# Kernel tuning notes

Hardware: AMD Instinct MI355X
Metric: run time of the kernel (lower is better)

The kernel has to match this reference:

```python
import jax
import jax.numpy as jnp
from jax import lax

D_MODEL = 2048
BATCH = 2
SEQ = 4096
DEPTH = 1
DEC_BATCH = 32
DEC_SEQ = 4
PAST_LEN = 8192
PAGE_SIZE = 128

N_HEADS_A = 16
HEAD_DIM_A = 64
KV_GROUPS_A = 2
CMP_BLOCK = 32
CMP_STRIDE = 16
CMP_HIDDEN = 256
SLC_BLOCK = 64
N_SELECT = 16
WINDOW = 512
N_HEADS_B = 8
HEAD_DIM_B = 128
IDX_HEADS = 16
IDX_DIM = 64
DSA_TOPK = 256
MEM_TOKENS = 256
MEM_HEADS = 4
MEM_HEAD_DIM = 128
D_FF = 5632
CONV_WIDTH = 3
ROPE_THETA = 500000.0
ROT_FRACTION = 4
Q_BLOCK = 128
EPS = 1e-6

KV_A = KV_GROUPS_A * HEAD_DIM_A
CMP_PER_SLC = SLC_BLOCK // CMP_STRIDE
DSA_ROW = 2 * HEAD_DIM_B + IDX_DIM
IN_SIZES = (N_HEADS_A * HEAD_DIM_A, 6 * KV_A, 3 * N_HEADS_A, N_HEADS_B * HEAD_DIM_B, 2 * HEAD_DIM_B,
            IDX_HEADS * IDX_DIM, IDX_DIM, IDX_HEADS, 2 * D_MODEL)
IN_OFFSETS = tuple(sum(IN_SIZES[:i + 1]) for i in range(len(IN_SIZES) - 1))
D_IN = sum(IN_SIZES)


def rmsnorm(x, g):
    xf = x.astype(jnp.float32)
    y = xf * lax.rsqrt(jnp.mean(xf * xf, axis=-1, keepdims=True) + EPS)
    return (y * g.astype(jnp.float32)).astype(x.dtype)


def rope_partial(x, pos):
    d = x.shape[-1]
    rot = d // ROT_FRACTION
    half = rot // 2
    inv = ROPE_THETA ** (-jnp.arange(half, dtype=jnp.float32) / half)
    ang = pos.astype(jnp.float32)[:, None] * inv[None, :]
    ang = ang.reshape((ang.shape[0],) + (1,) * (x.ndim - 3) + (half,))
    cos = jnp.cos(ang).astype(x.dtype)
    sin = jnp.sin(ang).astype(x.dtype)
    x1 = x[..., :half]
    x2 = x[..., half:rot]
    return jnp.concatenate([x1 * cos - x2 * sin, x2 * cos + x1 * sin, x[..., rot:]], axis=-1)


def masked_softmax(s, mask):
    s = jnp.where(mask, s, -jnp.inf)
    m = jnp.max(s, axis=-1, keepdims=True)
    m = jnp.where(jnp.isfinite(m), m, 0.0)
    e = jnp.exp(s - m)
    return e / jnp.maximum(jnp.sum(e, axis=-1, keepdims=True), 1e-30)


def pad_rows(a, n):
    return jnp.pad(a, [(0, 0), (0, n - a.shape[1])] + [(0, 0)] * (a.ndim - 2))


def gather_pages(pool, page_table):
    pages = pool[page_table]
    return pages.reshape((pages.shape[0], pages.shape[1] * pages.shape[2]) + pages.shape[3:])


def compress(raw, pe, w1, b1, w2):
    b, n, g, d = raw.shape
    nc = -(-n // CMP_STRIDE)
    ratio = CMP_BLOCK // CMP_STRIDE
    chunks = pad_rows(raw, (nc + ratio - 1) * CMP_STRIDE).reshape(b, nc + ratio - 1, CMP_STRIDE, g, d)
    blocks = jnp.concatenate([chunks[:, j:j + nc] for j in range(ratio)], axis=2) + pe[:, None, :]
    flat = jnp.swapaxes(blocks, 2, 3).reshape(b, nc, g, CMP_BLOCK * d)
    return jax.nn.gelu(flat @ w1 + b1) @ w2


def project(xn, w_in, pos):
    b, t, _ = xn.shape
    qa, kva, ga, qb, kvb, qi, ki, wi, gm = jnp.split(xn @ w_in, IN_OFFSETS, axis=-1)
    qa = qa.reshape(b, t, N_HEADS_A, HEAD_DIM_A)
    kva = kva.reshape(b, t, 6, KV_GROUPS_A, HEAD_DIM_A)
    kvb = kvb.reshape(b, t, 2, HEAD_DIM_B)
    gm = jax.nn.sigmoid(gm.reshape(b, t, 2, D_MODEL))
    return {
        'q_cmp': qa, 'q_rot': rope_partial(qa, pos),
        'k_cmp': kva[:, :, 0], 'v_cmp': kva[:, :, 1],
        'k_slc': rope_partial(kva[:, :, 2], pos), 'v_slc': kva[:, :, 3],
        'k_win': rope_partial(kva[:, :, 4], pos), 'v_win': kva[:, :, 5],
        'g_nsa': jax.nn.sigmoid(ga.reshape(b, t, 3, N_HEADS_A)),
        'q_b': rope_partial(qb.reshape(b, t, N_HEADS_B, HEAD_DIM_B), pos),
        'k_b': rope_partial(kvb[:, :, 0], pos), 'v_b': kvb[:, :, 1],
        'q_idx': rope_partial(qi.reshape(b, t, IDX_HEADS, IDX_DIM), pos),
        'k_idx': rope_partial(ki, pos), 'w_idx': wi,
        'g_a': gm[:, :, 0], 'g_b': gm[:, :, 1],
    }


def nsa_global(q_c, q_r, qpos, kc, vc, ks, vs):
    b, t, h, d = q_c.shape
    g = kc.shape[2]
    hpg = h // g
    nc = kc.shape[1]
    scale = d ** -0.5
    s = jnp.einsum('btghd,bngd->btghn', q_c.reshape(b, t, g, hpg, d), kc).astype(jnp.float32) * scale
    blk_last = jnp.arange(nc, dtype=jnp.int32) * CMP_STRIDE + (CMP_BLOCK - 1)
    p = masked_softmax(s, (blk_last[None, :] <= qpos[:, None])[None, :, None, None, :])
    o_cmp = jnp.einsum('btghn,bngd->btghd', p.astype(vc.dtype), vc)
    ns = ks.shape[1] // SLC_BLOCK
    imp = jnp.pad(p.sum(axis=3), ((0, 0), (0, 0), (0, 0), (0, ns * CMP_PER_SLC - nc)))
    imp = imp.reshape(b, t, g, ns, CMP_PER_SLC)
    score = imp.sum(-1) + jnp.pad(imp[..., -1], ((0, 0), (0, 0), (0, 0), (1, 0)))[..., :ns]
    blk = jnp.arange(ns, dtype=jnp.int32)[None, :]
    cur = (qpos // SLC_BLOCK)[:, None]
    visible = blk * SLC_BLOCK <= qpos[:, None]
    forced = (blk == 0) | (blk == cur) | (blk == cur - 1)
    score = jnp.where(forced[None, :, None, :], jnp.inf, jnp.where(visible[None, :, None, :], score, -jnp.inf))
    _, sel = lax.top_k(score, min(N_SELECT, ns))
    tok = (sel[..., None] * SLC_BLOCK + jnp.arange(SLC_BLOCK, dtype=jnp.int32)).reshape(b, t, g, -1)
    bi = jnp.arange(b)[:, None, None, None]
    gi = jnp.arange(g)[None, None, :, None]
    kg = ks[bi, tok, gi]
    vg = vs[bi, tok, gi]
    s2 = jnp.einsum('btghd,btgmd->btghm', q_r.reshape(b, t, g, hpg, d), kg).astype(jnp.float32) * scale
    p2 = masked_softmax(s2, (tok <= qpos[None, :, None, None])[:, :, :, None, :])
    o_slc = jnp.einsum('btghm,btgmd->btghd', p2.astype(vg.dtype), vg)
    return o_cmp.reshape(b, t, h, d), o_slc.reshape(b, t, h, d)


def window_attend(q, k, v, qpos, kpos):
    b, t, h, d = q.shape
    g = k.shape[2]
    s = jnp.einsum('btghd,bkgd->btghk', q.reshape(b, t, g, h // g, d), k).astype(jnp.float32) * d ** -0.5
    dist = qpos[:, None] - kpos[None, :]
    mask = (dist >= 0) & (dist < WINDOW) & (kpos >= 0)[None, :]
    p = masked_softmax(s, mask[None, :, None, None, :])
    return jnp.einsum('btghk,bkgd->btghd', p.astype(v.dtype), v).reshape(b, t, h, d)


def dsa_attend(q, q_idx, w_idx, qpos, k, v, k_idx, n_keep):
    b, t, h, d = q.shape
    n = k.shape[1]
    dots = jnp.einsum('bthd,bsd->bths', q_idx, k_idx).astype(jnp.float32) * IDX_DIM ** -0.5
    score = jnp.einsum('bth,bths->bts', w_idx.astype(jnp.float32) * IDX_HEADS ** -0.5, jax.nn.relu(dots))
    vis = jnp.arange(n, dtype=jnp.int32)[None, :] <= qpos[:, None]
    _, idx = lax.top_k(jnp.where(vis[None], score, -jnp.inf), n_keep)
    bi = jnp.arange(b)[:, None, None]
    kg = k[bi, idx]
    vg = v[bi, idx]
    s = jnp.einsum('bthd,btkd->bthk', q, kg).astype(jnp.float32) * d ** -0.5
    p = masked_softmax(s, (idx <= qpos[None, :, None])[:, :, None, :])
    return jnp.einsum('bthk,btkd->bthd', p.astype(vg.dtype), vg)


def nsa_combine(g, o_cmp, o_slc, o_win):
    return g[:, :, 0, :, None] * o_cmp + g[:, :, 1, :, None] * o_slc + g[:, :, 2, :, None] * o_win


def merge_branches(o_nsa, o_dsa, g_a, g_b, w_oa, w_ob, w_o):
    b, t = o_nsa.shape[:2]
    ya = o_nsa.reshape(b, t, -1) @ w_oa
    yb = o_dsa.reshape(b, t, -1) @ w_ob
    return (g_a * ya + g_b * yb) @ w_o


def mixer_prompt(xn, w_in, cmp_pe, cmp_w1, cmp_b1, cmp_w2, w_oa, w_ob, w_o):
    b, s, _ = xn.shape
    pos = jnp.arange(s, dtype=jnp.int32)
    p = project(xn, w_in, pos)
    kc = compress(p['k_cmp'], cmp_pe[0], cmp_w1[0], cmp_b1[0], cmp_w2[0])
    vc = compress(p['v_cmp'], cmp_pe[1], cmp_w1[1], cmp_b1[1], cmp_w2[1])
    n_rows = -(-s // SLC_BLOCK) * SLC_BLOCK
    ks = pad_rows(p['k_slc'], n_rows)
    vs = pad_rows(p['v_slc'], n_rows)
    nb = s // Q_BLOCK
    nback = -(-WINDOW // Q_BLOCK)

    def band(a):
        ap = jnp.pad(a, [(0, 0), (nback * Q_BLOCK, 0)] + [(0, 0)] * (a.ndim - 2))
        ap = ap.reshape((b, nb + nback, Q_BLOCK) + a.shape[2:])
        return jnp.moveaxis(jnp.concatenate([ap[:, j:j + nb] for j in range(nback + 1)], axis=2), 1, 0)

    kpos_p = jnp.arange(-nback * Q_BLOCK, s, dtype=jnp.int32).reshape(nb + nback, Q_BLOCK)
    kpos_band = jnp.concatenate([kpos_p[j:j + nb] for j in range(nback + 1)], axis=1)
    n_keep = min(DSA_TOPK, s // 4)

    def blocks(a):
        return jnp.moveaxis(a.reshape((b, nb, Q_BLOCK) + a.shape[2:]), 1, 0)

    def block_fn(xs):
        qc, qr, g, qb, qi, wi, kw, vw, qpos, kpos = xs
        o_cmp, o_slc = nsa_global(qc, qr, qpos, kc, vc, ks, vs)
        o_win = window_attend(qr, kw, vw, qpos, kpos)
        o_dsa = dsa_attend(qb, qi, wi, qpos, p['k_b'], p['v_b'], p['k_idx'], n_keep)
        return nsa_combine(g, o_cmp, o_slc, o_win), o_dsa

    xs = (blocks(p['q_cmp']), blocks(p['q_rot']), blocks(p['g_nsa']), blocks(p['q_b']), blocks(p['q_idx']),
          blocks(p['w_idx']), band(p['k_win']), band(p['v_win']), pos.reshape(nb, Q_BLOCK), kpos_band)
    o_nsa, o_dsa = lax.map(block_fn, xs)

    def unblock(a):
        return jnp.moveaxis(a, 0, 1).reshape((b, s) + a.shape[3:])

    y = merge_branches(unblock(o_nsa), unblock(o_dsa), p['g_a'], p['g_b'], w_oa, w_ob, w_o)
    nsa_rows = jnp.stack([p['k_cmp'], p['v_cmp'], p['k_slc'], p['v_slc']], axis=2)
    win_state = jnp.stack([p['k_win'], p['v_win']], axis=2)[:, -min(WINDOW, s):]
    dsa_rows = jnp.concatenate([p['k_b'], p['v_b'], p['k_idx']], axis=-1)
# ... rest of the reference not shown
```

## Files before the change

### kernel.hip

```cpp
#include <hip/hip_runtime.h>
#include <cstdio>
#include <cstdint>

#define DI __device__ __forceinline__
#define LAS __attribute__((address_space(3)))
typedef unsigned short bf16_t;
typedef short bf16x8 __attribute__((ext_vector_type(8)));
typedef float f32x4 __attribute__((ext_vector_type(4)));
typedef float f32x2 __attribute__((ext_vector_type(2)));
typedef unsigned u32x4 __attribute__((ext_vector_type(4)));
typedef unsigned u32x2 __attribute__((ext_vector_type(2)));

constexpr int DM = 2048, SEQ = 4096, TP = 8192, TS = 128, TT = 8320, MP = 8448;
constexpr int DIN = 8320, DINP = 8448, DFF = 5632, DFF2 = 11264;
constexpr int NPAGES = 64;
constexpr int C_QA = 0, C_KVA = 1024, C_GA = 1792, C_QB = 1840, C_KVB = 2864, C_QI = 3120, C_KI = 4144, C_WI = 4208, C_GM = 4224;
constexpr size_t O_YP = 0, O_YS = O_YP + (size_t)TP * DM, O_NSAP = O_YS + (size_t)TS * DM, O_NSAS = O_NSAP + (size_t)TP * 512, O_WINP = O_NSAS + (size_t)TS * 512,
                 O_WINS = O_WINP + (size_t)2 * 512 * 256, O_DSAP = O_WINS + (size_t)32 * 512 * 256, O_DSAS = O_DSAP + (size_t)TP * 320, O_MEMP = O_DSAS + (size_t)TS * 320,
                 O_CONVP = O_MEMP + (size_t)512 * 1024, O_CONVS = O_CONVP + (size_t)2 * 2 * DFF2, O_END = O_CONVS + (size_t)32 * 2 * DFF2;
static_assert(O_END == 29708288, "output size");
enum { I_XP = 0, I_XS, I_MEM, I_CNSA, I_SWIN, I_CDSA, I_CMEM, I_SCONV, I_PT, I_NG, I_WIN, I_PE, I_CW1, I_CB1, I_CW2, I_WOA, I_WOB, I_WO, I_WMQ, I_WMKV, I_WMO, I_WUP, I_CVW, I_CVB, I_WDN, I_FG, N_IN };

constexpr size_t al256(size_t x) { return (x + 255) & ~(size_t)255; }
constexpr size_t WS_CTL = 0, CTL_BYTES = 1u << 20;
// ... 296 lines not shown
    LDS_WAIT();
    const int c = lane & 7;
#pragma unroll
    for (int j = 0; j < 4; ++j) { const int n = (lane >> 3) + 8 * j; const LAS float* s = scr + (8 * c) * 33 + n;
        u32x4 o; o.x = cvt_pk_bf16(s[0 * 33], s[1 * 33]); o.y = cvt_pk_bf16(s[2 * 33], s[3 * 33]); o.z = cvt_pk_bf16(s[4 * 33], s[5 * 33]); o.w = cvt_pk_bf16(s[6 * 33], s[7 * 33]);
        *(u32x4*)(t.WT + (size_t)(t.n0 + n) * t.ldw + t.k0 + 8 * c) = o; }
    LDS_WAIT();
}
DI void rms_row_bf16(const float* xrow, const float* g, bf16_t* orow, int lane) {
    const f32x4* xr = (const f32x4*)xrow + lane; const f32x4* gr = (const f32x4*)g + lane;
    f32x4 v[8]; float s = 0.f;
#pragma unroll
    for (int j = 0; j < 8; ++j) { v[j] = xr[64 * j]; s += (v[j].x * v[j].x + v[j].y * v[j].y) + (v[j].z * v[j].z + v[j].w * v[j].w); }
    const float rstd = rsqrtf(wave_sum(s) * (1.f / 2048.f) + 1e-6f);
    u32x2* o8 = (u32x2*)orow + lane;
#pragma unroll
    for (int j = 0; j < 8; ++j) { const f32x4 gg = gr[64 * j]; o8[64 * j] = cvt4(v[j] * rstd * gg); }
}

constexpr int NT_IN = 32 * 260, NT_OA = 16 * 64, NT_O = 32 * 64, NT_MQ = 32 * 16, NT_MKV = 32 * 32, NT_MO = 8 * 64, NT_UP = 32 * 352, NT_DN = 88 * 64, NT_C1 = 32 * 8;
constexpr int N_PG = 32 * NPAGES, N_BP = 128, N_WC = 32 * 508;
constexpr int NT_ALL = NT_UP + NT_IN + NT_DN + NT_O + 2 * NT_OA + NT_MQ + NT_MKV + NT_MO + 2 * NT_C1;
constexpr int PI_REST = TT + 512 + 2 * N_PG + N_BP + N_WC;
DI TrItem tr_decode(const Args& a, int tix) {
    unsigned char* ws = a.ws; int r = tix; const float* W; bf16_t* WT; int K, N, ldw;
    if (r < NT_UP) { W = (const float*)a.in[I_WUP]; K = DM; N = DFF2; WT = (bf16_t*)(ws + WS_BT_UP); ldw = K; }
    else if ((r -= NT_UP) < NT_IN) { W = (const float*)a.in[I_WIN]; K = DM; N = DIN; WT = (bf16_t*)(ws + WS_BT_IN); ldw = K; }
    else if ((r -= NT_IN) < NT_DN) { W = (const float*)a.in[I_WDN]; K = DFF; N = DM; WT = (bf16_t*)(ws + WS_BT_DN); ldw = K; }
    else if ((r -= NT_DN) < NT_O) { W = (const float*)a.in[I_WO]; K = DM; N = DM; WT = (bf16_t*)(ws + WS_BT_O); ldw = K; }
    else if ((r -= NT_O) < NT_OA) { W = (const float*)a.in[I_WOA]; K = 1024; N = DM; WT = (bf16_t*)(ws + WS_BT_OA); ldw = 2048; }
    else if ((r -= NT_OA) < NT_OA) { W = (const float*)a.in[I_WOB]; K = 1024; N = DM; WT = (bf16_t*)(ws + WS_BT_OA) + 1024; ldw = 2048; }
    else if ((r -= NT_OA) < NT_MQ) { W = (const float*)a.in[I_WMQ]; K = DM; N = 512; WT = (bf16_t*)(ws + WS_BT_MQ); ldw = K; }
    else if ((r -= NT_MQ) < NT_MKV) { W = (const float*)a.in[I_WMKV]; K = DM; N = 1024; WT = (bf16_t*)(ws + WS_BT_MKV); ldw = K; }
    else if ((r -= NT_MKV) < NT_MO) { W = (const float*)a.in[I_WMO]; K = 512; N = DM; WT = (bf16_t*)(ws + WS_BT_MO); ldw = K; }
    else if ((r -= NT_MO) < NT_C1) { W = (const float*)a.in[I_CW1]; K = 2048; N = 256; WT = (bf16_t*)(ws + WS_BT_C1); ldw = K; }
    else { r -= NT_C1; W = (const float*)a.in[I_CW1] + (size_t)2048 * 256; K = 2048; N = 256; WT = (bf16_t*)(ws + WS_BT_C1) + (size_t)256 * 2048; ldw = K; }
    const int nblk = N / 32; TrItem t; t.W = W; t.WT = WT; t.N = N; t.ldw = ldw; t.k0 = 64 * (r / nblk); t.n0 = 32 * (r % nblk); return t;
}
DI void prologue_item(const Args& a, LAS float* scr, int lane, int it) {
    unsigned char* ws = a.ws; int r = it;
    if (r < TT) {
        const float* xrow = r < TP ? (const float*)a.in[I_XP] + (size_t)r * DM : (const float*)a.in[I_XS] + (size_t)(r - TP) * DM;
        rms_row_bf16(xrow, (const float*)a.in[I_NG], (bf16_t*)(ws + WS_XN) + (size_t)r * DM, lane); return; } r -= TT;
    if (r < 512) { rms_row_bf16((const float*)a.in[I_MEM] + (size_t)r * DM, (const float*)a.in[I_NG] + 2 * DM, (bf16_t*)(ws + WS_MEMN) + (size_t)r * DM, lane); return; } r -= 512;
    if (r < N_PG) {
        const int db = r >> 6, pj = r & 63; const int page = ((const int*)a.in[I_PT])[db * NPAGES + pj];
        const float* src = (const float*)a.in[I_CNSA] + (size_t)page * 128 * 512;
        bf16_t* dst = (bf16_t*)(ws + WS_KCRAW) + KCS_OFF;
        const int c = lane >> 5, g = (lane >> 4) & 1, d0 = (lane & 15) * 4;
        bf16_t* drow = dst + ((size_t)((db * 2 + c) * 2 + g) * 8192 + pj * 128) * 64 + d0;
#pragma unroll 16
        for (int s = 0; s < 128; ++s) { const f32x4 v = *(const f32x4*)(src + (size_t)s * 512 + lane * 4); *(u32x2*)(drow + (size_t)s * 64) = cvt4(v); }
        return; } r -= N_PG;
    if (r < N_PG) {
        const int db = r >> 6, pj = r & 63; const int page = ((const int*)a.in[I_PT])[db * NPAGES + pj];
        const float* src = (const float*)a.in[I_CDSA] + (size_t)page * 128 * 320 + 256;
        bf16_t* dst = (bf16_t*)(ws + WS_KIFS) + ((size_t)db * 513 + pj * 8) * 1024;
        const int sl = lane >> 4, d0 = (lane & 15) * 4;
#pragma unroll 16
        for (int i = 0; i < 32; ++i) { const int slot = 4 * i + sl; const f32x4 v = *(const f32x4*)(src + (size_t)slot * 320 + d0);
            *(u32x2*)(dst + ((size_t)(slot >> 4) * 2 + (d0 >> 5)) * 512 + (((d0 >> 3) & 3) * 16 + (slot & 15)) * 8 + ((d0 >> 2) & 1) * 4) = cvt4(v); }
        return; } r -= N_PG;
    if (r < N_BP) {
        const int kv = r >> 6, nch = (r >> 4) & 3, kch = r & 15, n = nch * 64 + lane;
        const float* pe = (const float*)a.in[I_PE] + (size_t)kv * 2048 + kch * 128; const float* w1 = (const float*)a.in[I_CW1] + ((size_t)kv * 2048 + kch * 128) * 256 + n;
        float acc = 0.f;
#pragma unroll 8
        for (int k = 0; k < 128; ++k) acc += pe[k] * w1[(size_t)k * 256];
        ((float*)(ws + WS_BPART))[(kch * 2 + kv) * 256 + n] = acc; return; } r -= N_BP;
    {
        const int db = r / 508, j = r % 508;
        const f32x4 v = *((const f32x4*)((const float*)a.in[I_SWIN] + ((size_t)db * 512 + j + 4) * 256) + lane);
        *((f32x4*)(a.out + O_WINS + ((size_t)db * 512 + j) * 256) + lane) = v; }
}
DI void phase0(const Args& a, LAS unsigned char* lds, int pm = 3, int r0 = 0, int r1 = PI_REST) {
    const int tid = threadIdx.x, lane = tid & 63, wave = __builtin_amdgcn_readfirstlane(tid >> 6);
    const int gw = blockIdx.x * NWAVES + wave, NGW = gridDim.x * NWAVES;
    LAS float* scr = (LAS float*)(lds + wave * 16384);
    unsigned char* ws = a.ws;
    if ((pm & 1) && gw < NT_ALL) {
        float va[32], vb[32]; TrItem ta = tr_decode(a, gw), tb = ta; tr_load(ta, lane, va);
#pragma unroll 1
        for (int tix = gw; tix < NT_ALL; tix += 2 * NGW) {
            const bool h1 = tix + NGW < NT_ALL; if (h1) { tb = tr_decode(a, tix + NGW); tr_load(tb, lane, vb); }
            tr_store(ta, scr, lane, va);
            if (!h1) break;
            const bool h2 = tix + 2 * NGW < NT_ALL; if (h2) { ta = tr_decode(a, tix + 2 * NGW); tr_load(ta, lane, va); }
            tr_store(tb, scr, lane, vb);
        }
    }
    if (pm & 2) {
#pragma unroll 1
        for (int it = r0 + gw; it < r1; it += NGW) prologue_item(a, scr, lane, it); }
    { const size_t gt = (size_t)blockIdx.x * NTHR + tid, NG = (size_t)gridDim.x * NTHR; const u32x4 z = (u32x4){0u, 0u, 0u, 0u};
      u32x4* p1 = (u32x4*)((bf16_t*)(ws + WS_BT_IN) + (size_t)DIN * DM); u32x4* p2 = (u32x4*)((bf16_t*)(ws + WS_XN) + (size_t)TT * DM);
      for (size_t i = gt; i < (size_t)128 * DM / 8; i += NG) { p1[i] = z; p2[i] = z; }
      float* ss = (float*)(ws + WS_SS); for (size_t i = gt; i < (size_t)2 * TP; i += NG) ss[i] = 0.f; }
}

DI f32x4 rope4(f32x4 v, f32x4 pv, int d0, int half, int tb, float cv, float sv) {
    const int fi = tb + (d0 & (half - 1));
    f32x4 c, s;
    c.x = __shfl(cv, fi); c.y = __shfl(cv, fi + 1); c.z = __shfl(cv, fi + 2); c.w = __shfl(cv, fi + 3);
    s.x = __shfl(sv, fi); s.y = __shfl(sv, fi + 1); s.z = __shfl(sv, fi + 2); s.w = __shfl(sv, fi + 3);
    const f32x4 lo = v * c - pv * s, hi = v * c + pv * s;
    return d0 < half ? lo : (d0 < 2 * half ? hi : v);
}
DI f32x4 ldbf4p(const bf16_t* p) { const u32x2 w = *(const u32x2*)p; f32x4 r; r.x = __uint_as_float(w.x << 16); r.y = __uint_as_float(w.x & 0xffff0000u); r.z = __uint_as_float(w.y << 16); r.w = __uint_as_float(w.y & 0xffff0000u); return r; }
DI f32x4 sig4(f32x4 v) { f32x4 r; r.x = sigmoidf_(v.x); r.y = sigmoidf_(v.y); r.z = sigmoidf_(v.z); r.w = sigmoidf_(v.w); return r; }

DI void phase2(const Args& a, LAS unsigned char* lds) {
    const int tid = threadIdx.x, lane = tid & 63, wave = __builtin_amdgcn_readfirstlane(tid >> 6);
    const int gw = blockIdx.x * NWAVES + wave, NGW = gridDim.x * NWAVES;
// ... 87 lines not shown
    pg8::EpiEach<FP1> E{FP1{(bf16_t*)(ws + WS_P), a.out + O_MEMP}};
    pg8::gemm_phase(lds, g, S, E);
}
struct CmpOrder { int G, c;
    DI bool next(int i, pg8::Unit& u) const { const int L = i * G + c; if (L >= 264) return false; u.pn = L / 132; u.pm = L % 132; u.ks = 0; return true; }
    DI size_t offA(const pg8::Unit& u) const { const int rt = u.pm, kv = u.pn; size_t e;
        if (rt < 4) { const int b = rt >> 1, g = rt & 1; e = (size_t)((b * 2 + kv) * 2 + g) * KCP_ROWS * 64; }
        else { const int s = rt - 4, db = s >> 2, g = (s >> 1) & 1, half = s & 1; e = KCS_OFF + ((size_t)((db * 2 + kv) * 2 + g) * 8192 + half * 4096) * 64; }
        return e * 2; }
    DI size_t offB(const pg8::Unit& u) const { return (size_t)u.pn * 256 * 2048 * 2; }
    DI int ktiles(const pg8::Unit&, int K) const { return K; }
};
DI float gelu_tanh(float x) { const float u = 0.7978845608028654f * (x + 0.044715f * x * x * x); const float t = 1.f - 2.f / (1.f + __expf(2.f * u)); return 0.5f * x * (1.f + t); }
struct FCmpH { const float* biasc; bf16_t* HC;
    DI void operator()(const pg8::Unit& u, int row, int col, f32x4 v) const { const f32x4 bb = *(const f32x4*)(biasc + u.pn * 256 + col); f32x4 x = v + bb;
        x.x = gelu_tanh(x.x); x.y = gelu_tanh(x.y); x.z = gelu_tanh(x.z); x.w = gelu_tanh(x.w);
        *(u32x2*)(HC + ((size_t)(u.pn * 132 + u.pm) * 256 + row) * 256 + col) = cvt4(x); } };
DI void phase3(const Args& a, LAS unsigned char* lds) {
    unsigned char* ws = a.ws;
    pg8::Gemm g{(const bf16_t*)(ws + WS_KCRAW), (const bf16_t*)(ws + WS_BT_C1), 1024, 2048, 2048};
    CmpOrder S{(int)gridDim.x, (int)blockIdx.x};
    pg8::EpiEach<FCmpH> E{FCmpH{(const float*)(ws + WS_BIASC), (bf16_t*)(ws + WS_HC)}};
    pg8::gemm_phase(lds, g, S, E);
}
DI void phase4(const Args& a, LAS unsigned char* lds) {
    const int tid = threadIdx.x, lane = tid & 63, wave = __builtin_amdgcn_readfirstlane(tid >> 6);
    const int gw = blockIdx.x * NWAVES + wave, NGW = gridDim.x * NWAVES;
    unsigned char* ws = a.ws;
    LAS bf16_t* W2T = (LAS bf16_t*)lds;
    const float* w2 = (const float*)a.in[I_CW2];
    for (int idx = tid; idx < 2 * 256 * 64; idx += NTHR) { const int kv = idx >> 14, k = (idx >> 6) & 255, n = idx & 63; W2T[(kv * 64 + n) * 264 + k] = (bf16_t)(cvt_pk_bf16(w2[idx], 0.f) & 0xffffu); }
    __syncthreads();
    const bf16_t* HC = (const bf16_t*)(ws + WS_HC); bf16_t* KCF = (bf16_t*)(ws + WS_KCF);
    const int kg = lane >> 4, c16 = lane & 15;
    constexpr int NIT = 2 * HC_ROWS / 16;
    for (int it = gw; it < NIT; it += NGW) {
        const int kv = it / (HC_ROWS / 16), row0 = (it % (HC_ROWS / 16)) * 16;
        f32x4 acc[4];
#pragma unroll
        for (int nt = 0; nt < 4; ++nt) acc[nt] = (f32x4){0.f, 0.f, 0.f, 0.f};
#pragma unroll
        for (int ks = 0; ks < 8; ++ks) {
            const bf16x8 bfr = *(const bf16x8*)(HC + ((size_t)kv * HC_ROWS + row0 + c16) * 256 + 32 * ks + 8 * kg);
#pragma unroll
            for (int nt = 0; nt < 4; ++nt) { const bf16x8 afr = *(const LAS bf16x8*)(W2T + (kv * 64 + 16 * nt + c16) * 264 + 32 * ks + 8 * kg); acc[nt] = MFMA16(afr, bfr, acc[nt]); }
        }
        const int R = row0 + c16, rt = R >> 8, iin = R & 255; int seq, g, blk;
        if (rt < 4) { seq = rt >> 1; g = rt & 1; blk = iin; } else { const int s = rt - 4; seq = 2 + (s >> 2); g = (s >> 1) & 1; blk = (s & 1) * 256 + iin; }
        bf16_t* tile = KCF + ((size_t)(seq * 2 + g) * 16 + (blk >> 5)) * 4096; const int slot = blk & 31;
        if (kv == 0) {
#pragma unroll
            for (int nt = 0; nt < 4; ++nt) { const int d0 = 16 * nt + 4 * kg; *(u32x2*)(tile + (((d0 >> 5) * 2 + (slot >> 4)) * 64 + ((d0 >> 3) & 3) * 16 + (slot & 15)) * 8 + ((d0 >> 2) & 1) * 4) = cvt4(acc[nt]); }
        } else {
            const int kgv = (slot & 15) >> 2, jv = (slot & 3) + ((slot >> 4) << 2);
#pragma unroll
            for (int nt = 0; nt < 4; ++nt) { const u32x2 w = cvt4(acc[nt]); bf16_t* t0 = tile + 2048 + ((nt * 64 + kgv * 16 + 4 * kg) * 8) + jv;
                t0[0] = (bf16_t)(w.x & 0xffffu); t0[8] = (bf16_t)(w.x >> 16); t0[16] = (bf16_t)(w.y & 0xffffu); t0[24] = (bf16_t)(w.y >> 16); }
        }
    }
}

struct RowInfo { bool pr; int b, db, pos, seq; };
DI RowInfo rowinfo(int r) { RowInfo ri; ri.pr = r < TP; const int q = r - TP; ri.b = r >> 12; ri.db = q >> 2; ri.pos = ri.pr ? (r & 4095) : 8192 + (q & 3); ri.seq = ri.pr ? ri.b : 2 + ri.db; return ri; }
DI float xmax16(float x) { const auto r = __builtin_amdgcn_permlane16_swap(__float_as_uint(x), __float_as_uint(x), false, false); return fmaxf(__uint_as_float(r[0]), __uint_as_float(r[1])); }
DI float xmax32(float x) { const auto r = __builtin_amdgcn_permlane32_swap(__float_as_uint(x), __float_as_uint(x), false, false); return fmaxf(__uint_as_float(r[0]), __uint_as_float(r[1])); }
DI float xsum16(float x) { const auto r = __builtin_amdgcn_permlane16_swap(__float_as_uint(x), __float_as_uint(x), false, false); return __uint_as_float(r[0]) + __uint_as_float(r[1]); }
DI float xsum32(float x) { const auto r = __builtin_amdgcn_permlane32_swap(__float_as_uint(x), __float_as_uint(x), false, false); return __uint_as_float(r[0]) + __uint_as_float(r[1]); }
template <int CTRL> DI float dppf(float x) { return __int_as_float(__builtin_amdgcn_update_dpp(0, __float_as_int(x), CTRL, 0xF, 0xF, true)); }
DI float sum8(float x) { x += dppf<0xB1>(x); x += dppf<0x4E>(x); x += dppf<0x141>(x); return x; }
DI float sum16r(float x) { x = sum8(x); x += dppf<0x140>(x); return x; }
DI int q_next(unsigned* ctr, int lane) { int v = 0; if (lane == 0) v = (int)__hip_atomic_fetch_add(ctr, 1u, __ATOMIC_RELAXED, __HIP_MEMORY_SCOPE_AGENT); return __builtin_amdgcn_readfirstlane(v); }

template <int D> struct Flash { f32x4 o[D / 16]; float m, l; };
template <int D> DI void flash_init(Flash<D>& f) {
#pragma unroll
    for (int i = 0; i < D / 16; ++i) f.o[i] = (f32x4){0.f, 0.f, 0.f, 0.f};
    f.m = -INFINITY; f.l = 0.f; }
template <int D> DI float flash_linv(const Flash<D>& f) { return 1.f / fmaxf(xsum32(xsum16(f.l)), 1e-30f); }
DI bf16x8 ldk8(const float* p) { return cvt8(*(const f32x4*)p, *(const f32x4*)(p + 4)); }
DI int kslot(int kg, int j) { return j < 4 ? 4 * kg + j : 16 + 4 * kg + (j - 4); }
constexpr float LOG2E = 1.4426950408889634f;
DI float max8(const float (&v)[8]) { return fmaxf(fmaxf(fmaxf(v[0], v[1]), fmaxf(v[2], v[3])), fmaxf(fmaxf(v[4], v[5]), fmaxf(v[6], v[7]))); }
template <int D> DI void flash_rebase(Flash<D>& f, float mx) {
    mx = xmax32(xmax16(mx));
    const float mnew = fmaxf(f.m, mx), msafe = (mnew == -INFINITY) ? 0.f : mnew, alpha = __builtin_amdgcn_exp2f(f.m - msafe);
    f.l *= alpha; f.m = mnew;
#pragma unroll
    for (int dt = 0; dt < D / 16; ++dt) f.o[dt] *= alpha;
}
DI bf16x8 pack_p(const float (&p)[8]) { u32x4 w; w.x = cvt_pk_bf16(p[0], p[1]); w.y = cvt_pk_bf16(p[2], p[3]); w.z = cvt_pk_bf16(p[4], p[5]); w.w = cvt_pk_bf16(p[6], p[7]); return __builtin_bit_cast(bf16x8, w); }
template <int D> DI bf16x8 flash_update(Flash<D>& f, const float (&t)[8]) {
    const float mx = max8(t);
    if (!__all(mx <= f.m + 11.5f)) flash_rebase<D>(f, mx);
    const float mref = (f.m == -INFINITY) ? 0.f : f.m;
// ... 294 lines not shown
    for (int g0 = 0; g0 < n4; g0 += 64) {
        const int g = g0 + lane; u32x4 u4 = (u32x4){0u, 0u, 0u, 0u}; if (g < n4) u4 = ((const LAS u32x4*)sc)[g];
        bool gt[4], eq[4]; int pg = 0, pe = 0, tg = 0, te = 0;
#pragma unroll
        for (int e = 0; e < 4; ++e) { const bool in = 4 * g + e < n; gt[e] = in && u4[e] > thr; eq[e] = in && u4[e] == thr;
            const unsigned long long bg = __ballot(gt[e]), be = __ballot(eq[e]); pg += __popcll(bg & lm); pe += __popcll(be & lm); tg += __popcll(bg); te += __popcll(be); }
        int gb = run_gt + pg, eb = run_eq + pe;
#pragma unroll
        for (int e = 0; e < 4; ++e) { const int opos = gb + min(eb, need_eq); if ((gt[e] || (eq[e] && eb < need_eq)) && opos < 256) idxp[opos] = 4 * g + e; gb += gt[e] ? 1 : 0; eb += eq[e] ? 1 : 0; }
        run_gt += tg; run_eq += te;
    }
    LDS_WAIT();
}

constexpr int CW_Q0 = 8192;
DI void phase5(const Args& a, LAS unsigned char* lds, int qb = 0, int pm = 7) {
    const int tid = threadIdx.x, lane = tid & 63, wave = __builtin_amdgcn_readfirstlane(tid >> 6);
    unsigned* ctl = (unsigned*)(a.ws + WS_CTL);
    if (pm & 1) { const int bid = blockIdx.x, G = gridDim.x;
#pragma unroll 1
      for (int j = bid; j < TS; j += G) { idx_item_block(a, lds, TP + j); __syncthreads(); } }
    if (pm & 2) { LAS unsigned char* wl = lds + wave * 8192;
#pragma unroll 1
      for (;;) { const int it = q_next(ctl + CW_Q0 + qb, lane); if (it >= 128 + 8192) break;
          if (it < 128) { const int g = it & 1, db = it >> 2, tp = (it >> 1) & 1; cmp_item(a, wl, 2 + db, TP + db * 4 + 2 * tp, 8192 + 2 * tp, g, lane); }
          else { const int j = it - 128, g = j & 1, b = (j >> 1) & 1, tp = 2047 - (j >> 2); cmp_item(a, wl, b, b * 4096 + 2 * tp, 2 * tp, g, lane); } } }
    __syncthreads();
    if (pm & 4) { LAS unsigned char* wl = lds + wave * 17408;
#pragma unroll 1
      for (;;) { const int it = q_next(ctl + CW_Q0 + qb + 64, lane); if (it >= TP) break; const int b = it & 1, s = 4095 - (it >> 1); idx_item_wave(a, wl, b * 4096 + s, lane); } }
}

DI const float* win_ptr(const Args& a, const RowInfo& ri, int pos, int kv, int g) {
    const float* KW = (const float*)(a.ws + WS_KW);
    if (ri.pr) return KW + ((size_t)ri.b * 4096 + pos) * 256 + kv * 128 + g * 64;
    if (pos < 8192) return (const float*)a.in[I_SWIN] + (((size_t)ri.db * 512 + (pos - 7680)) * 2 + kv) * 128 + g * 64;
    return KW + ((size_t)TP + ri.db * 4 + (pos - 8192)) * 256 + kv * 128 + g * 64;
}
DI const float* slc_ptr(const Args& a, const RowInfo& ri, int pos, int c, int g) {
    if (ri.pr) return a.out + O_NSAP + (((size_t)ri.b * 4096 + pos) * 4 + c) * 128 + g * 64;
    if (pos < 8192) return (const float*)a.in[I_CNSA] + (((size_t)((const int*)a.in[I_PT])[ri.db * NPAGES + (pos >> 7)] * 128 + (pos & 127)) * 4 + c) * 128 + g * 64;
    return a.out + O_NSAS + (((size_t)ri.db * 4 + pos - 8192) * 4 + c) * 128 + g * 64;
}
constexpr float C64 = 0.125f * LOG2E, C128 = 0.08838834764831845f * LOG2E;
DI void nsa2_item_sample(const Args& a, LAS unsigned char* wl, int r, int g, int lane) {
    unsigned char* ws = a.ws;
    const RowInfo ri = rowinfo(r); const int qpos = ri.pos;
    const int kg = lane >> 4, c16 = lane & 15, hh = c16 & 7, head = g * 8 + hh;
    const int kpar = lane >> 5, kvoff = ((lane >> 4) & 1) * 128 + (lane & 15) * 4;
    bf16x8 qf[2];
    { const bf16_t* QR = (const bf16_t*)(ws + WS_QR);
#pragma unroll
      for (int ks = 0; ks < 2; ++ks) qf[ks] = *(const bf16x8*)(QR + (size_t)r * 1024 + head * 64 + 32 * ks + 8 * kg); }
    Flash<64> fw; flash_init(fw);
    Flash<64> fs; flash_init(fs);
    f32x4 rg[16];
    { const int lo = max(0, qpos - 511), b0 = lo & ~31, nst = ((qpos - b0) >> 5) + 1;
#define WLOAD(BASE) { _Pragma("unroll") for (int j = 0; j < 16; ++j) rg[j] = *(const f32x4*)(win_ptr(a, ri, min(max((BASE) + 2 * j + kpar, lo), qpos), 0, g) + kvoff); }
      WLOAD(b0)
      for (int st = 0; st < nst; ++st) { const int base = b0 + 32 * st;
          LDS_WAIT(); st64(wl, rg, lane);
          if (st + 1 < nst) WLOAD(base + 32)
          unsigned okm = 0u;
#pragma unroll
          for (int j = 0; j < 8; ++j) { const int p = base + kslot(kg, j); okm |= (p >= lo && p <= qpos) ? (1u << j) : 0u; }
          LDS_WAIT(); lds_step<64>(fw, qf, wl, okm, C64, lane);
      }
#undef WLOAD
    }
// ... 69 lines not shown
        flash_tile64(fw, qf, buf[i], full, okm, C64); if (++T > T1) break; }
      for (;;) { WIN_STEP(0) WIN_STEP(1) WIN_STEP(2) }
#undef WIN_LD
#undef WIN_STEP
    }
    Flash<64> fs0; flash_init(fs0);
    { bf16x8 qf[2];
#pragma unroll
      for (int ks = 0; ks < 2; ++ks) qf[ks] = *(const bf16x8*)(QR + (size_t)r0 * 1024 + head * 64 + 32 * ks + 8 * kg);
      slc_walk(fs0, qf, tb, (const int*)(ws + WS_SEL) + ((size_t)r0 * 2 + g) * 16, qpos0, lane); }
    Flash<64> fs1; flash_init(fs1);
    { bf16x8 qf[2];
#pragma unroll
      for (int ks = 0; ks < 2; ++ks) qf[ks] = *(const bf16x8*)(QR + (size_t)(r0 + 1) * 1024 + head * 64 + 32 * ks + 8 * kg);
      slc_walk(fs1, qf, tb, (const int*)(ws + WS_SEL) + ((size_t)(r0 + 1) * 2 + g) * 16, qpos0 + 1, lane); }
    const float* GN = (const float*)(ws + WS_GN) + (size_t)myrow * 48;
    const float li0 = flash_linv(fs0), li1 = flash_linv(fs1);
    const float g0 = GN[head], g1 = GN[16 + head] * (tl ? li1 : li0), g2 = GN[32 + head] * flash_linv(fw);
    const float* OC = (const float*)(ws + WS_OCMP) + (size_t)myrow * 1024 + head * 64 + 4 * kg;
    bf16_t* ON = (bf16_t*)(ws + WS_ONSA) + (size_t)myrow * 2048 + head * 64 + 4 * kg;
#pragma unroll
    for (int dt = 0; dt < 4; ++dt) { const f32x4 oc = *(const f32x4*)(OC + 16 * dt); const f32x4 os = tl ? fs1.o[dt] : fs0.o[dt]; *(u32x2*)(ON + 16 * dt) = cvt4(oc * g0 + os * g1 + fw.o[dt] * g2); }
}
constexpr int DSA_LSTRIDE = 528, DSA_WL = 32 * DSA_LSTRIDE + 1024 + 256;
DI void dsa_item(const Args& a, LAS unsigned char* wl, int r, int lane) {
    unsigned char* ws = a.ws;
    const RowInfo ri = rowinfo(r); const int nvalid = min(256, ri.pos + 1);
    const int kg = lane >> 4, c16 = lane & 15, hh = c16 & 7;
    bf16x8 qf[4];
    { const bf16_t* QB = (const bf16_t*)(ws + WS_QB);
#pragma unroll
      for (int ks = 0; ks < 4; ++ks) qf[ks] = *(const bf16x8*)(QB + (size_t)r * 1024 + hh * 128 + 32 * ks + 8 * kg); }
    const int* idxp = (const int*)(ws + WS_IDX) + (size_t)r * 256;
    Flash<128> f; flash_init(f);
    const int nst = (nvalid + 31) >> 5;
    LAS int* lidx = (LAS int*)(wl + 32 * DSA_LSTRIDE);
#pragma unroll
    for (int q = 0; q < 4; ++q) lidx[lane + 64 * q] = idxp[lane + 64 * q];
    LDS_WAIT();
    if (ri.pr) {
        const bf16_t* DB = (const bf16_t*)(ws + WS_DSAB) + (size_t)ri.b * 4096 * 256;
        const int hr = lane >> 5, ch = lane & 31;
        u32x4 rg[16];
#pragma unroll
        for (int i = 0; i < 16; ++i) { const int id = lidx[2 * i + hr]; rg[i] = *(const u32x4*)(DB + (size_t)max(id, 0) * 256 + ch * 8); }
        for (int st = 0; st < nst; ++st) {
            LDS_WAIT();
// ... 17 lines not shown
            const float* rp = id < 8192 ? (const float*)a.in[I_CDSA] + ((size_t)lpt[id >> 7] * 128 + (id & 127)) * 320 : a.out + O_DSAS + ((size_t)ri.db * 4 + id - 8192) * 320; rg[i] = *(const f32x4*)(rp + 4 * lane); } }
        DLOAD(0)
        for (int st = 0; st < nst; ++st) {
            LDS_WAIT(); st128(wl, rg, lane);
            unsigned okm = 0u;
#pragma unroll
            for (int j = 0; j < 8; ++j) okm |= (lidx[32 * st + kslot(kg, j)] >= 0) ? (1u << j) : 0u;
            if (st + 1 < nst) DLOAD(st + 1)
            LDS_WAIT();
            lds_step<128>(f, qf, wl, okm, C128, lane);
        }
#undef DLOAD
    }
    LDS_WAIT();
    const float inv = flash_linv(f);
    bf16_t* OD = (bf16_t*)(ws + WS_ONSA) + (size_t)r * 2048 + 1024 + hh * 128 + 4 * kg;
#pragma unroll
    for (int dt = 0; dt < 8; ++dt) if (c16 < 8) *(u32x2*)(OD + 16 * dt) = cvt4(f.o[dt] * inv);
}
DI void phase6(const Args& a, LAS unsigned char* lds, int qb = 0, int pm = 3) {
    const int tid = threadIdx.x, lane = tid & 63, wave = __builtin_amdgcn_readfirstlane(tid >> 6);
    unsigned* ctl = (unsigned*)(a.ws + WS_CTL);
#pragma unroll 1
    for (;;) { if (!(pm & 1)) break; const int it = q_next(ctl + CW_Q0 + qb + 128, lane); if (it >= 2 * TS + TP) break;
        if (it < 2 * TS) nsa2_item_sample(a, lds + wave * DSA_WL, TP + (it >> 1), it & 1, lane);
        else { const int j = it - 2 * TS, g = j & 1, b = (j >> 1) & 1, tp = 2047 - (j >> 2); nsa2_item_pair(a, b * 4096 + 2 * tp, g, lane); } }
    if (pm & 2) { LAS unsigned char* wl = lds + wave * DSA_WL;
#pragma unroll 1
      for (;;) { const int it = q_next(ctl + CW_Q0 + qb + 192, lane); if (it >= TT) break; dsa_item(a, wl, it < TS ? TP + it : it - TS, lane); } }
}

DI void phase11(const Args& a, LAS unsigned char* lds) {
    const int tid = threadIdx.x, lane = tid & 63, wave = __builtin_amdgcn_readfirstlane(tid >> 6);
    const int gw = blockIdx.x * NWAVES + wave, NGW = gridDim.x * NWAVES;
    unsigned char* ws = a.ws;
    const int kg = lane >> 4, c16 = lane & 15;
#pragma unroll 1
    for (int it = gw; it < 2048 + 128; it += NGW) {
        int myrow, h; const float* kvb; bool st_ok;
        if (it < 2048) { const int rg = it >> 2; h = it & 3; myrow = rg * 16 + c16; kvb = a.out + O_MEMP + (size_t)(rg >> 8) * 256 * 1024 + h * 128; st_ok = true; }
        else { const int j = it - 2048, db = j >> 2; h = j & 3; myrow = TP + db * 4 + (c16 & 3); kvb = (const float*)a.in[I_CMEM] + (size_t)db * 256 * 1024 + h * 128; st_ok = c16 < 4; }
        bf16x8 qf[4];
        { const bf16_t* QM = (const bf16_t*)(ws + WS_QMB);
#pragma unroll
          for (int ks = 0; ks < 4; ++ks) qf[ks] = *(const bf16x8*)(QM + (size_t)myrow * 512 + h * 128 + 32 * ks + 8 * kg); }
        Flash<128> f; flash_init(f);
        LAS unsigned char* wl = lds + wave * DSA_WL;
        f32x4 rg[32];
#define MLOAD(ST) { _Pragma("unroll") for (int i = 0; i < 32; ++i) rg[i] = *(const f32x4*)(kvb + (size_t)(32 * (ST) + i) * 1024 + (lane >> 5) * 512 + (lane & 31) * 4); }
        MLOAD(0)
        for (int st = 0; st < 8; ++st) {
            LDS_WAIT(); st128(wl, rg, lane);
// ... 298 lines not shown
```

Measured before the change: 2.531 ms.

## Shard work-queue counters and defer weight transposes to overlap the compression GEMM

Replaces the single atomic work-queue counters with 32 sharded counters, indexed by block id, to cut contention on global atomics in the compression, indexer, NSA and DSA phases. Moves the weight conversion/transposes not needed early (up, down, out projections, etc.) out of the prologue. They now run in the compression-GEMM phase on blocks 8 and above, so they overlap with useful work. The transpose order is rearranged so the early-needed weights come first. Sharding changes the processing order and can unbalance tails, and the deferred transposes compete with the GEMM for bandwidth. It also assumes those weights are not read before that phase.

```diff
diff --git a/kernel.hip b/kernel.hip
--- a/kernel.hip
+++ b/kernel.hip
@@ -342,20 +342,39 @@
 constexpr int N_PG = 32 * NPAGES, N_BP = 128, N_WC = 32 * 508;
 constexpr int NT_ALL = NT_UP + NT_IN + NT_DN + NT_O + 2 * NT_OA + NT_MQ + NT_MKV + NT_MO + 2 * NT_C1;
 constexpr int PI_REST = TT + 512 + 2 * N_PG + N_BP + N_WC;
+constexpr int NT_FIRST = NT_IN + NT_MKV + 2 * NT_C1;
 DI TrItem tr_decode(const Args& a, int tix) {
     unsigned char* ws = a.ws; int r = tix; const float* W; bf16_t* WT; int K, N, ldw;
-    if (r < NT_UP) { W = (const float*)a.in[I_WUP]; K = DM; N = DFF2; WT = (bf16_t*)(ws + WS_BT_UP); ldw = K; }
-    else if ((r -= NT_UP) < NT_IN) { W = (const float*)a.in[I_WIN]; K = DM; N = DIN; WT = (bf16_t*)(ws + WS_BT_IN); ldw = K; }
-    else if ((r -= NT_IN) < NT_DN) { W = (const float*)a.in[I_WDN]; K = DFF; N = DM; WT = (bf16_t*)(ws + WS_BT_DN); ldw = K; }
+    if (r < NT_IN) { W = (const float*)a.in[I_WIN]; K = DM; N = DIN; WT = (bf16_t*)(ws + WS_BT_IN); ldw = K; }
+    else if ((r -= NT_IN) < NT_MKV) { W = (const float*)a.in[I_WMKV]; K = DM; N = 1024; WT = (bf16_t*)(ws + WS_BT_MKV); ldw = K; }
+    else if ((r -= NT_MKV) < NT_C1) { W = (const float*)a.in[I_CW1]; K = 2048; N = 256; WT = (bf16_t*)(ws + WS_BT_C1); ldw = K; }
+    else if ((r -= NT_C1) < NT_C1) { W = (const float*)a.in[I_CW1] + (size_t)2048 * 256; K = 2048; N = 256; WT = (bf16_t*)(ws + WS_BT_C1) + (size_t)256 * 2048; ldw = K; }
+    else if ((r -= NT_C1) < NT_UP) { W = (const float*)a.in[I_WUP]; K = DM; N = DFF2; WT = (bf16_t*)(ws + WS_BT_UP); ldw = K; }
+    else if ((r -= NT_UP) < NT_DN) { W = (const float*)a.in[I_WDN]; K = DFF; N = DM; WT = (bf16_t*)(ws + WS_BT_DN); ldw = K; }
     else if ((r -= NT_DN) < NT_O) { W = (const float*)a.in[I_WO]; K = DM; N = DM; WT = (bf16_t*)(ws + WS_BT_O); ldw = K; }
     else if ((r -= NT_O) < NT_OA) { W = (const float*)a.in[I_WOA]; K = 1024; N = DM; WT = (bf16_t*)(ws + WS_BT_OA); ldw = 2048; }
     else if ((r -= NT_OA) < NT_OA) { W = (const float*)a.in[I_WOB]; K = 1024; N = DM; WT = (bf16_t*)(ws + WS_BT_OA) + 1024; ldw = 2048; }
     else if ((r -= NT_OA) < NT_MQ) { W = (const float*)a.in[I_WMQ]; K = DM; N = 512; WT = (bf16_t*)(ws + WS_BT_MQ); ldw = K; }
-    else if ((r -= NT_MQ) < NT_MKV) { W = (const float*)a.in[I_WMKV]; K = DM; N = 1024; WT = (bf16_t*)(ws + WS_BT_MKV); ldw = K; }
-    else if ((r -= NT_MKV) < NT_MO) { W = (const float*)a.in[I_WMO]; K = 512; N = DM; WT = (bf16_t*)(ws + WS_BT_MO); ldw = K; }
-    else if ((r -= NT_MO) < NT_C1) { W = (const float*)a.in[I_CW1]; K = 2048; N = 256; WT = (bf16_t*)(ws + WS_BT_C1); ldw = K; }
-    else { r -= NT_C1; W = (const float*)a.in[I_CW1] + (size_t)2048 * 256; K = 2048; N = 256; WT = (bf16_t*)(ws + WS_BT_C1) + (size_t)256 * 2048; ldw = K; }
+    else { r -= NT_MQ; W = (const float*)a.in[I_WMO]; K = 512; N = DM; WT = (bf16_t*)(ws + WS_BT_MO); ldw = K; }
     const int nblk = N / 32; TrItem t; t.W = W; t.WT = WT; t.N = N; t.ldw = ldw; t.k0 = 64 * (r / nblk); t.n0 = 32 * (r % nblk); return t;
+}
+DI void tr_fill(const Args& a, LAS unsigned char* lds, unsigned* ctr, int lo, int hi) {
+    const int tid = threadIdx.x, lane = tid & 63, wave = __builtin_amdgcn_readfirstlane(tid >> 6);
+    LAS float* scr = (LAS float*)(lds + wave * 16384);
+    unsigned* sctr = ctr + 64 * (blockIdx.x & 31);
+#define TRQ() ({ int v_ = 0; if (lane == 0) v_ = (int)__hip_atomic_fetch_add(sctr, 1u, __ATOMIC_RELAXED, __HIP_MEMORY_SCOPE_AGENT); lo + (int)(blockIdx.x & 31) + 32 * __builtin_amdgcn_readfirstlane(v_); })
+    int i0 = TRQ(); if (i0 >= hi) return;
+    float va[32], vb[32]; TrItem ta = tr_decode(a, i0), tb = ta; tr_load(ta, lane, va);
+#pragma unroll 1
+    for (;;) {
+        const int i1 = TRQ(); const bool h1 = i1 < hi; if (h1) { tb = tr_decode(a, i1); tr_load(tb, lane, vb); }
+        tr_store(ta, scr, lane, va);
+        if (!h1) break;
+        const int i2 = TRQ(); const bool h2 = i2 < hi; if (h2) { ta = tr_decode(a, i2); tr_load(ta, lane, va); }
+        tr_store(tb, scr, lane, vb);
+        if (!h2) break;
+    }
+#undef TRQ
 }
 DI void prologue_item(const Args& a, LAS float* scr, int lane, int it) {
     unsigned char* ws = a.ws; int r = it;
@@ -393,22 +412,24 @@
         const f32x4 v = *((const f32x4*)((const float*)a.in[I_SWIN] + ((size_t)db * 512 + j + 4) * 256) + lane);
         *((f32x4*)(a.out + O_WINS + ((size_t)db * 512 + j) * 256) + lane) = v; }
 }
+DI void tr_strided(const Args& a, LAS float* scr, int lane, int lo, int hi, int widx, int nw) {
+    if (lo + widx >= hi) return;
+    float va[32], vb[32]; TrItem ta = tr_decode(a, lo + widx), tb = ta; tr_load(ta, lane, va);
+#pragma unroll 1
+    for (int tix = lo + widx; tix < hi; tix += 2 * nw) {
+        const bool h1 = tix + nw < hi; if (h1) { tb = tr_decode(a, tix + nw); tr_load(tb, lane, vb); }
+        tr_store(ta, scr, lane, va);
+        if (!h1) break;
+        const bool h2 = tix + 2 * nw < hi; if (h2) { ta = tr_decode(a, tix + 2 * nw); tr_load(ta, lane, va); }
+        tr_store(tb, scr, lane, vb);
+    }
+}
 DI void phase0(const Args& a, LAS unsigned char* lds, int pm = 3, int r0 = 0, int r1 = PI_REST) {
     const int tid = threadIdx.x, lane = tid & 63, wave = __builtin_amdgcn_readfirstlane(tid >> 6);
     const int gw = blockIdx.x * NWAVES + wave, NGW = gridDim.x * NWAVES;
     LAS float* scr = (LAS float*)(lds + wave * 16384);
     unsigned char* ws = a.ws;
-    if ((pm & 1) && gw < NT_ALL) {
-        float va[32], vb[32]; TrItem ta = tr_decode(a, gw), tb = ta; tr_load(ta, lane, va);
-#pragma unroll 1
-        for (int tix = gw; tix < NT_ALL; tix += 2 * NGW) {
-            const bool h1 = tix + NGW < NT_ALL; if (h1) { tb = tr_decode(a, tix + NGW); tr_load(tb, lane, vb); }
-            tr_store(ta, scr, lane, va);
-            if (!h1) break;
-            const bool h2 = tix + 2 * NGW < NT_ALL; if (h2) { ta = tr_decode(a, tix + 2 * NGW); tr_load(ta, lane, va); }
-            tr_store(tb, scr, lane, vb);
-        }
-    }
+    if (pm & 1) tr_strided(a, scr, lane, 0, NT_FIRST, gw, NGW);
     if (pm & 2) {
 #pragma unroll 1
         for (int it = r0 + gw; it < r1; it += NGW) prologue_item(a, scr, lane, it); }
@@ -542,6 +563,8 @@
     CmpOrder S{(int)gridDim.x, (int)blockIdx.x};
     pg8::EpiEach<FCmpH> E{FCmpH{(const float*)(ws + WS_BIASC), (bf16_t*)(ws + WS_HC)}};
     pg8::gemm_phase(lds, g, S, E);
+    if (blockIdx.x >= 8) { const int wave = __builtin_amdgcn_readfirstlane(threadIdx.x >> 6);
+        tr_strided(a, (LAS float*)(lds + wave * 16384), threadIdx.x & 63, NT_FIRST, NT_ALL, (blockIdx.x - 8) * NWAVES + wave, (gridDim.x - 8) * NWAVES); }
 }
 DI void phase4(const Args& a, LAS unsigned char* lds) {
     const int tid = threadIdx.x, lane = tid & 63, wave = __builtin_amdgcn_readfirstlane(tid >> 6);
@@ -580,6 +603,7 @@
     }
 }
 
+constexpr int DSA_LSTRIDE = 528, DSA_WL = 32 * DSA_LSTRIDE + 1024 + 256;
 struct RowInfo { bool pr; int b, db, pos, seq; };
 DI RowInfo rowinfo(int r) { RowInfo ri; ri.pr = r < TP; const int q = r - TP; ri.b = r >> 12; ri.db = q >> 2; ri.pos = ri.pr ? (r & 4095) : 8192 + (q & 3); ri.seq = ri.pr ? ri.b : 2 + ri.db; return ri; }
 DI float xmax16(float x) { const auto r = __builtin_amdgcn_permlane16_swap(__float_as_uint(x), __float_as_uint(x), false, false); return fmaxf(__uint_as_float(r[0]), __uint_as_float(r[1])); }
@@ -590,6 +614,8 @@
 DI float sum8(float x) { x += dppf<0xB1>(x); x += dppf<0x4E>(x); x += dppf<0x141>(x); return x; }
 DI float sum16r(float x) { x = sum8(x); x += dppf<0x140>(x); return x; }
 DI int q_next(unsigned* ctr, int lane) { int v = 0; if (lane == 0) v = (int)__hip_atomic_fetch_add(ctr, 1u, __ATOMIC_RELAXED, __HIP_MEMORY_SCOPE_AGENT); return __builtin_amdgcn_readfirstlane(v); }
+constexpr int QSH = 32;
+DI int qs_next(unsigned* ctr, int lane) { const int sh = blockIdx.x & (QSH - 1); return sh + QSH * q_next(ctr + 64 * sh, lane); }
 
 template <int D> struct Flash { f32x4 o[D / 16]; float m, l; };
 template <int D> DI void flash_init(Flash<D>& f) {
@@ -930,13 +956,13 @@
       for (int j = bid; j < TS; j += G) { idx_item_block(a, lds, TP + j); __syncthreads(); } }
     if (pm & 2) { LAS unsigned char* wl = lds + wave * 8192;
 #pragma unroll 1
-      for (;;) { const int it = q_next(ctl + CW_Q0 + qb, lane); if (it >= 128 + 8192) break;
+      for (;;) { const int it = qs_next(ctl + CW_Q0 + qb, lane); if (it >= 128 + 8192) break;
           if (it < 128) { const int g = it & 1, db = it >> 2, tp = (it >> 1) & 1; cmp_item(a, wl, 2 + db, TP + db * 4 + 2 * tp, 8192 + 2 * tp, g, lane); }
           else { const int j = it - 128, g = j & 1, b = (j >> 1) & 1, tp = 2047 - (j >> 2); cmp_item(a, wl, b, b * 4096 + 2 * tp, 2 * tp, g, lane); } } }
     __syncthreads();
     if (pm & 4) { LAS unsigned char* wl = lds + wave * 17408;
 #pragma unroll 1
-      for (;;) { const int it = q_next(ctl + CW_Q0 + qb + 64, lane); if (it >= TP) break; const int b = it & 1, s = 4095 - (it >> 1); idx_item_wave(a, wl, b * 4096 + s, lane); } }
+      for (;;) { const int it = qs_next(ctl + CW_Q0 + qb + 2048, lane); if (it >= TP) break; const int b = it & 1, s = 4095 - (it >> 1); idx_item_wave(a, wl, b * 4096 + s, lane); } }
 }
 
 DI const float* win_ptr(const Args& a, const RowInfo& ri, int pos, int kv, int g) {
@@ -951,8 +977,10 @@
     return a.out + O_NSAS + (((size_t)ri.db * 4 + pos - 8192) * 4 + c) * 128 + g * 64;
 }
 constexpr float C64 = 0.125f * LOG2E, C128 = 0.08838834764831845f * LOG2E;
-DI void nsa2_item_sample(const Args& a, LAS unsigned char* wl, int r, int g, int lane) {
-    unsigned char* ws = a.ws;
+DI void nsa2_item_sample(const Args& a, LAS unsigned char* lds, int r, int g, int lane) {
+    unsigned char* ws = a.ws;
+    int wv = __builtin_amdgcn_readfirstlane(threadIdx.x >> 6); asm volatile("" : "+s"(wv));
+    LAS unsigned char* wl = lds + wv * DSA_WL;
     const RowInfo ri = rowinfo(r); const int qpos = ri.pos;
     const int kg = lane >> 4, c16 = lane & 15, hh = c16 & 7, head = g * 8 + hh;
     const int kpar = lane >> 5, kvoff = ((lane >> 4) & 1) * 128 + (lane & 15) * 4;
@@ -1068,7 +1096,6 @@
 #pragma unroll
     for (int dt = 0; dt < 4; ++dt) { const f32x4 oc = *(const f32x4*)(OC + 16 * dt); const f32x4 os = tl ? fs1.o[dt] : fs0.o[dt]; *(u32x2*)(ON + 16 * dt) = cvt4(oc * g0 + os * g1 + fw.o[dt] * g2); }
 }
-constexpr int DSA_LSTRIDE = 528, DSA_WL = 32 * DSA_LSTRIDE + 1024 + 256;
 DI void dsa_item(const Args& a, LAS unsigned char* wl, int r, int lane) {
     unsigned char* ws = a.ws;
     const RowInfo ri = rowinfo(r); const int nvalid = min(256, ri.pos + 1);
@@ -1132,12 +1159,12 @@
     const int tid = threadIdx.x, lane = tid & 63, wave = __builtin_amdgcn_readfirstlane(tid >> 6);
     unsigned* ctl = (unsigned*)(a.ws + WS_CTL);
 #pragma unroll 1
-    for (;;) { if (!(pm & 1)) break; const int it = q_next(ctl + CW_Q0 + qb + 128, lane); if (it >= 2 * TS + TP) break;
-        if (it < 2 * TS) nsa2_item_sample(a, lds + wave * DSA_WL, TP + (it >> 1), it & 1, lane);
+    for (;;) { if (!(pm & 1)) break; const int it = qs_next(ctl + CW_Q0 + qb + 4096, lane); if (it >= 2 * TS + TP) break;
+        if (it < 2 * TS) nsa2_item_sample(a, lds, TP + (it >> 1), it & 1, lane);
         else { const int j = it - 2 * TS, g = j & 1, b = (j >> 1) & 1, tp = 2047 - (j >> 2); nsa2_item_pair(a, b * 4096 + 2 * tp, g, lane); } }
     if (pm & 2) { LAS unsigned char* wl = lds + wave * DSA_WL;
 #pragma unroll 1
-      for (;;) { const int it = q_next(ctl + CW_Q0 + qb + 192, lane); if (it >= TT) break; dsa_item(a, wl, it < TS ? TP + it : it - TS, lane); } }
+      for (;;) { const int it = qs_next(ctl + CW_Q0 + qb + 6144, lane); if (it >= TT) break; dsa_item(a, wl, it < TS ? TP + it : it - TS, lane); } }
 }
 
 DI void phase11(const Args& a, LAS unsigned char* lds) {
```

New measurement: 2.307 ms. 1.1x faster.
